# Kernel optimization log

Hardware: AMD Instinct MI355X
Metric: run time of the kernel (lower is better)

The kernel has to match this reference:

```python
"""Hybrid streaming-encoder trunk layer (Hymba-style parallel head groups).

Inputs:  x   (BATCH, SEQ, D_MODEL) float32  residual stream
         mem (BATCH, MEM_TOKENS, D_MODEL) float32  fixed memory tokens
Output:  (BATCH, SEQ, D_MODEL)

Per layer:
  h += W_out [ RWKV7_group(P_rwkv) || DiffAttn_group(P_diff) ],  P = RMSNorm(h) @ W_in
  h += MemoryCrossAttention(RMSNorm(h), RMSNorm(mem))
  h += relu(RMSNorm(h) @ W_up)^2 @ W_down
final RMSNorm.
All sequence mixers are chunk-causal (CHUNK frames per chunk).
"""
import math
import jax, jax.numpy as jnp
from jax import lax

D_MODEL = 1024
BATCH = 8
SEQ = 4096
DEPTH = 1

CHUNK = 64
Q_BLOCK = 128
MEM_TOKENS = 256
D_MIX = D_MODEL
RWKV_HEAD = 64
RWKV_WIDTH = D_MIX // 2
RWKV_HEADS = RWKV_WIDTH // RWKV_HEAD
DECAY_LORA = 64
AAA_LORA = 64
GATE_LORA = 128
RWKV_COLS = 3 * RWKV_WIDTH + DECAY_LORA + AAA_LORA + GATE_LORA
GN_EPS = 64e-5
DIFF_WIDTH = D_MIX - RWKV_WIDTH
DIFF_HEADS = 4
DIFF_VDIM = DIFF_WIDTH // DIFF_HEADS
DIFF_QKDIM = DIFF_VDIM // 2
DIFF_COLS = 3 * DIFF_WIDTH
D_IN_TOTAL = RWKV_COLS + DIFF_COLS
MEM_HEADS = 4
MEM_HEAD_DIM = D_MODEL // MEM_HEADS
D_FF = 4 * D_MODEL
RMS_EPS = 1e-5
NEG_INF = -1e30


def rms_norm(x, w, eps=RMS_EPS):
    xf = x.astype(jnp.float32)
    y = xf * lax.rsqrt(jnp.mean(jnp.square(xf), axis=-1, keepdims=True) + eps)
    return (y * w.astype(jnp.float32)).astype(x.dtype)


def rwkv7_scan(r, decay, k, v, kk, a):
    """Generalised delta-rule recurrence of RWKV-7, per head.
    S_t = S_{t-1} (diag(w_t) - kk_t^T (a_t * kk_t)) + v_t^T k_t ;  y_t = S_t r_t
    inputs (B, S, H, N) float32; state (B, H, N_v, N_k)."""
    B, S, H, N = r.shape
    xs = tuple(jnp.moveaxis(t, 1, 0) for t in (r, decay, k, v, kk, a))

    def step(state, inp):
        r_t, w_t, k_t, v_t, kk_t, a_t = inp
        sa = jnp.einsum("bhvk,bhk->bhv", state, -kk_t)
        state = (state * w_t[:, :, None, :]
                 + sa[..., None] * (kk_t * a_t)[:, :, None, :]
                 + v_t[..., None] * k_t[:, :, None, :])
        y = jnp.einsum("bhvk,bhk->bhv", state, r_t)
        return state, y

    s0 = jnp.zeros((B, H, N, N), jnp.float32)
    _, ys = lax.scan(step, s0, xs)
    return jnp.moveaxis(ys, 0, 1)


def rwkv7_group(p, mu, w0, w_dec_up, a0, a_up, g_up, k_k, k_a, r_k, lnx_w, lnx_b):
    """RWKV-7 time mixing on its column block p (B, S, RWKV_COLS)."""
    B, S, _ = p.shape
    p_prev = jnp.pad(p, ((0, 0), (1, 0), (0, 0)))[:, :-1]
    p = p + (p_prev - p) * mu
    r, k, v, wd, ad, gd = jnp.split(
        p, [RWKV_WIDTH, 2 * RWKV_WIDTH, 3 * RWKV_WIDTH,
            3 * RWKV_WIDTH + DECAY_LORA, 3 * RWKV_WIDTH + DECAY_LORA + AAA_LORA], axis=-1)
    f32 = jnp.float32
    w_log = -jax.nn.softplus(-(w0 + jnp.tanh(wd) @ w_dec_up)) - 0.5
    decay = jnp.exp(-jnp.exp(w_log.astype(f32)))
    a = jax.nn.sigmoid((a0 + ad @ a_up).astype(f32))
    g = jax.nn.sigmoid(gd) @ g_up
    heads = lambda t: t.astype(f32).reshape(B, S, RWKV_HEADS, RWKV_HEAD)
    kk = heads(k * k_k)
    kk = kk / jnp.maximum(jnp.sqrt(jnp.sum(jnp.square(kk), -1, keepdims=True)), 1e-12)
    k_mod = k.astype(f32) * (1.0 + (a - 1.0) * k_a)
    rh, kh, vh, ah, wh = heads(r), heads(k_mod), heads(v), heads(a), heads(decay)
    y = rwkv7_scan(rh, wh, kh, vh, kk, ah)
    mean = jnp.mean(y, -1, keepdims=True)
    var = jnp.mean(jnp.square(y - mean), -1, keepdims=True)
    y = ((y - mean) * lax.rsqrt(var + GN_EPS)).reshape(B, S, RWKV_WIDTH)
    y = y * lnx_w + lnx_b
    bonus = jnp.sum(rh * kh * r_k, -1, keepdims=True) * vh
    y = y + bonus.reshape(B, S, RWKV_WIDTH)
    return (y * g).astype(p.dtype)


def diff_attn_group(p, lam_q1, lam_k1, lam_q2, lam_k2, subln_w, lam_init):
    """Differential attention (NoPE, block-causal chunk mask) on p (B, S, DIFF_COLS)."""
    B, S, _ = p.shape
    q, k, v = jnp.split(p, [DIFF_WIDTH, 2 * DIFF_WIDTH], axis=-1)
    q = q.reshape(B, S, DIFF_HEADS, 2, DIFF_QKDIM)
    k = k.reshape(B, S, DIFF_HEADS, 2, DIFF_QKDIM)
    v = v.reshape(B, S, DIFF_HEADS, DIFF_VDIM)
    q1, q2 = q[..., 0, :], q[..., 1, :]
    k1, k2 = k[..., 0, :], k[..., 1, :]
    f32 = jnp.float32
    lam = (jnp.exp(jnp.sum(lam_q1 * lam_k1).astype(f32))
           - jnp.exp(jnp.sum(lam_q2 * lam_k2).astype(f32)) + lam_init)
    scale = DIFF_QKDIM ** -0.5
    outs = []
    for qb in range(S // Q_BLOCK):
        qs, qe = qb * Q_BLOCK, (qb + 1) * Q_BLOCK
        mask = (jnp.arange(qe) // CHUNK)[None, :] <= (jnp.arange(qs, qe) // CHUNK)[:, None]
        s1 = jnp.einsum("bqhd,bkhd->bhqk", q1[:, qs:qe], k1[:, :qe]).astype(f32) * scale
        s2 = jnp.einsum("bqhd,bkhd->bhqk", q2[:, qs:qe], k2[:, :qe]).astype(f32) * scale
        p1 = jax.nn.softmax(jnp.where(mask, s1, NEG_INF), axis=-1)
        p2 = jax.nn.softmax(jnp.where(mask, s2, NEG_INF), axis=-1)
        attn = (p1 - lam * p2).astype(v.dtype)
        outs.append(jnp.einsum("bhqk,bkhd->bqhd", attn, v[:, :qe]))
    o = jnp.concatenate(outs, axis=1)
    o = rms_norm(o, subln_w) * (1.0 - lam_init)
    return o.reshape(B, S, DIFF_WIDTH)


def memory_cross_attn(hn, memn, w_mq, w_mk, w_mv, w_mo):
    B, S, _ = hn.shape
    M = memn.shape[1]
    q = (hn @ w_mq).reshape(B, S, MEM_HEADS, MEM_HEAD_DIM)
    k = (memn @ w_mk).reshape(B, M, MEM_HEADS, MEM_HEAD_DIM)
    v = (memn @ w_mv).reshape(B, M, MEM_HEADS, MEM_HEAD_DIM)
    s = jnp.einsum("bshd,bmhd->bhsm", q, k).astype(jnp.float32) * (MEM_HEAD_DIM ** -0.5)
    pr = jax.nn.softmax(s, axis=-1).astype(v.dtype)
    o = jnp.einsum("bhsm,bmhd->bshd", pr, v).reshape(B, S, D_MODEL)
    return o @ w_mo


def setup_inputs(seed: int = 0) -> dict:
    key = jax.random.key(seed)
    ks = jax.random.split(key, 32)
    f32 = jnp.float32
    nrm = lambda k, shape, s: jax.random.normal(k, shape, f32) * s
    L = DEPTH
    return {
        "x": nrm(ks[0], (BATCH, SEQ, D_MODEL), 1.0),
        "mem": nrm(ks[1], (BATCH, MEM_TOKENS, D_MODEL), 1.0),
        "norm_mix_w": 1.0 + nrm(ks[2], (L, D_MODEL), 0.05),
        "w_in": nrm(ks[3], (L, D_MODEL, D_IN_TOTAL), D_MODEL ** -0.5),
        "mu_shift": jax.random.uniform(ks[4], (L, RWKV_COLS), f32),
        "w_decay0": jnp.linspace(-6.0, -1.0, RWKV_WIDTH, dtype=f32)[None] + nrm(ks[5], (L, RWKV_WIDTH), 0.1),
        "w_decay_up": nrm(ks[6], (L, DECAY_LORA, RWKV_WIDTH), 0.1),
        "a0": nrm(ks[7], (L, RWKV_WIDTH), 0.1),
        "a_up": nrm(ks[8], (L, AAA_LORA, RWKV_WIDTH), AAA_LORA ** -0.5),
        "g_up": nrm(ks[9], (L, GATE_LORA, RWKV_WIDTH), GATE_LORA ** -0.5),
        "k_k": 0.85 + nrm(ks[10], (L, RWKV_WIDTH), 0.05),
        "k_a": 1.0 + nrm(ks[11], (L, RWKV_WIDTH), 0.05),
        "r_k": nrm(ks[12], (L, RWKV_HEADS, RWKV_HEAD), 0.1),
        "lnx_w": 1.0 + nrm(ks[13], (L, RWKV_WIDTH), 0.05),
        "lnx_b": nrm(ks[14], (L, RWKV_WIDTH), 0.02),
        "lam_q1": nrm(ks[15], (L, DIFF_QKDIM), 0.1),
        "lam_k1": nrm(ks[16], (L, DIFF_QKDIM), 0.1),
        "lam_q2": nrm(ks[17], (L, DIFF_QKDIM), 0.1),
        "lam_k2": nrm(ks[18], (L, DIFF_QKDIM), 0.1),
        "subln_w": 1.0 + nrm(ks[19], (L, DIFF_VDIM), 0.05),
        "w_out": nrm(ks[20], (L, D_MIX, D_MODEL), D_MIX ** -0.5),
        "norm_mem_w": 1.0 + nrm(ks[21], (L, D_MODEL), 0.05),
        "norm_src_w": 1.0 + nrm(ks[22], (L, D_MODEL), 0.05),
        "w_mq": nrm(ks[23], (L, D_MODEL, D_MODEL), D_MODEL ** -0.5),
        "w_mk": nrm(ks[24], (L, D_MODEL, D_MODEL), D_MODEL ** -0.5),
        "w_mv": nrm(ks[25], (L, D_MODEL, D_MODEL), D_MODEL ** -0.5),
        "w_mo": nrm(ks[26], (L, D_MODEL, D_MODEL), D_MODEL ** -0.5),
        "norm_mlp_w": 1.0 + nrm(ks[27], (L, D_MODEL), 0.05),
        "w_up": nrm(ks[28], (L, D_MODEL, D_FF), D_MODEL ** -0.5),
        "w_down": nrm(ks[29], (L, D_FF, D_MODEL), D_FF ** -0.5),
        "norm_final_w": 1.0 + nrm(ks[30], (D_MODEL,), 0.05),
    }


def reference(x, mem, norm_mix_w, w_in, mu_shift, w_decay0, w_decay_up, a0, a_up, g_up,
              k_k, k_a, r_k, lnx_w, lnx_b, lam_q1, lam_k1, lam_q2, lam_k2, subln_w, w_out,
              norm_mem_w, norm_src_w, w_mq, w_mk, w_mv, w_mo, norm_mlp_w, w_up, w_down,
              norm_final_w):
    h = x
    for l in range(DEPTH):
        lam_init = 0.8 - 0.6 * math.exp(-0.3 * l)
        proj = rms_norm(h, norm_mix_w[l]) @ w_in[l]
        p_rwkv, p_diff = proj[..., :RWKV_COLS], proj[..., RWKV_COLS:]
        y_rwkv = rwkv7_group(p_rwkv, mu_shift[l], w_decay0[l], w_decay_up[l], a0[l], a_up[l],
                             g_up[l], k_k[l], k_a[l], r_k[l], lnx_w[l], lnx_b[l])
        y_diff = diff_attn_group(p_diff, lam_q1[l], lam_k1[l], lam_q2[l], lam_k2[l],
                                 subln_w[l], lam_init)
        h = h + jnp.concatenate([y_rwkv, y_diff], axis=-1) @ w_out[l]
        h = h + memory_cross_attn(rms_norm(h, norm_mem_w[l]), rms_norm(mem, norm_src_w[l]),
                                  w_mq[l], w_mk[l], w_mv[l], w_mo[l])
        hn = rms_norm(h, norm_mlp_w[l])
        h = h + jnp.square(jax.nn.relu(hn @ w_up[l])) @ w_down[l]
    return rms_norm(h, norm_final_w)
```

## Files before the change

### kernel.hip

```cpp
#include <hip/hip_runtime.h>
#include <hip/hip_cooperative_groups.h>
#include <cstdio>
namespace cg = cooperative_groups;

#define DI __device__ __forceinline__
typedef unsigned short u16;
using bf16x8 = __attribute__((ext_vector_type(8))) short;
using f32x4 = __attribute__((ext_vector_type(4))) float;
using u16x4 = __attribute__((ext_vector_type(4))) unsigned short;

constexpr int T_TOK = 32768, SEQ = 4096, DM = 1024;
constexpr long MiB = 1024L * 1024L;

DI u16 f2bf(float x) { unsigned u = __float_as_uint(x); u += 0x7fffu + ((u >> 16) & 1u); return (u16)(u >> 16); }
DI float bf2f(u16 h) { return __uint_as_float(((unsigned)h) << 16); }
DI float wave_sum(float v) {
#pragma unroll
  for (int o = 32; o > 0; o >>= 1) v += __shfl_xor(v, o);
  return v;
}
DI f32x4 mfma16(bf16x8 a, bf16x8 b, f32x4 c) { return __builtin_amdgcn_mfma_f32_16x16x32_bf16(a, b, c, 0, 0, 0); }
DI u16x4 pack4(f32x4 v) { u16x4 r; r[0] = f2bf(v[0]); r[1] = f2bf(v[1]); r[2] = f2bf(v[2]); r[3] = f2bf(v[3]); return r; }

struct Params {
  const float *x, *mem, *norm_mix_w, *w_in, *mu, *w0, *w_dec_up, *a0, *a_up, *g_up, *k_k, *k_a, *r_k, *lnx_w, *lnx_b;
  const float *lam_q1, *lam_k1, *lam_q2, *lam_k2, *subln_w, *w_out, *norm_mem_w, *norm_src_w, *w_mq, *w_mk, *w_mv, *w_mo;
  const float *norm_mlp_w, *w_up, *w_down, *norm_final_w;
  float* out;
  u16 *wt_in, *wt_out, *wt_mq, *wt_mk, *wt_mv, *wt_mo, *wt_up, *wt_down, *wt_dec, *wt_a, *wt_g;
  u16 *xn, *pr, *qkd, *vt, *hid, *mix, *qmem, *memn, *kmem, *vtmem, *lora_in;
  float* e_buf; u16 *asig, *gbuf;
  u16 *c_mp, *c_yh, *c_nc, *c_y0; float* c_gc;
};

DI void transpose_w(const float* __restrict__ W, u16* __restrict__ Wt, int K, int N, int bid, int nb, char* smem) {
  float(*tile)[65] = (float(*)[65])smem;
  const int tid = threadIdx.x;
  const int tn = N / 64, nt = (K / 64) * tn;
  for (int t = bid; t < nt; t += nb) {
    const int k0 = (t / tn) * 64, n0 = (t % tn) * 64;
#pragma unroll
    for (int i = 0; i < 4; ++i) {
      const int r = (tid >> 4) + i * 16, c = (tid & 15) * 4;
      const float4 v = *(const float4*)(W + (long)(k0 + r) * N + n0 + c);
      tile[r][c] = v.x; tile[r][c + 1] = v.y; tile[r][c + 2] = v.z; tile[r][c + 3] = v.w;
    }
    __syncthreads();
#pragma unroll
    for (int i = 0; i < 2; ++i) {
      const int c = tid + i * 256, n = c >> 3, kk = (c & 7) * 8;
      uint4 o;
      o.x = f2bf(tile[kk][n]) | ((unsigned)f2bf(tile[kk + 1][n]) << 16);
      o.y = f2bf(tile[kk + 2][n]) | ((unsigned)f2bf(tile[kk + 3][n]) << 16);
      o.z = f2bf(tile[kk + 4][n]) | ((unsigned)f2bf(tile[kk + 5][n]) << 16);
      o.w = f2bf(tile[kk + 6][n]) | ((unsigned)f2bf(tile[kk + 7][n]) << 16);
// ... 13 lines not shown
    float ss = 0.f;
#pragma unroll
    for (int i = 0; i < 4; ++i) {
      v[i] = p[lane + i * 64];
      ss += v[i].x * v[i].x + v[i].y * v[i].y + v[i].z * v[i].z + v[i].w * v[i].w;
    }
    ss = wave_sum(ss);
    const float rs = rsqrtf(ss * (1.f / 1024.f) + 1e-5f);
#pragma unroll
    for (int i = 0; i < 4; ++i) {
      const float4 wv = ((const float4*)w)[lane + i * 64];
      f32x4 y;
      y[0] = v[i].x * rs * wv.x; y[1] = v[i].y * rs * wv.y; y[2] = v[i].z * rs * wv.z; y[3] = v[i].w * rs * wv.w;
      if (BF) {
        *(u16x4*)((u16*)outp + (long)row * 1024 + (lane + i * 64) * 4) = pack4(y);
      } else {
        *(f32x4*)((float*)outp + (long)row * 1024 + (lane + i * 64) * 4) = y;
      }
    }
  }
}

constexpr int GBM = 128, GBN = 128, GBK = 64, GLD = 72;
template <class Epi>
DI void gemm_phase(const u16* __restrict__ A, int lda, const u16* __restrict__ Bt, int ldb, int M, int N, int K, Epi epi,
                   int bid, int nb, char* smem) {
  u16* sA = (u16*)smem;
  u16* sB = sA + 2 * GBM * GLD;
  const int tid = threadIdx.x, lane = tid & 63, wid = tid >> 6, wr = wid >> 1, wc = wid & 1;
  const int fr = lane & 15, fq = lane >> 4;
  const int ntn = N / GBN, ntiles = (M / GBM) * ntn, nk = K / GBK;
  const int lrow = tid >> 3, lkc = (tid & 7) * 8;
  for (int tile = bid; tile < ntiles; tile += nb) {
    const int tm = tile / ntn, tn = tile % ntn;
    const u16* Ag = A + (long)(tm * GBM + lrow) * lda + lkc;
    const u16* Bg = Bt + (long)(tn * GBN + lrow) * ldb + lkc;
    f32x4 acc[4][4];
#pragma unroll
    for (int m = 0; m < 4; ++m)
#pragma unroll
      for (int n = 0; n < 4; ++n) acc[m][n] = (f32x4){0.f, 0.f, 0.f, 0.f};
    uint4 ra[4], rb[4];
#pragma unroll
    for (int i = 0; i < 4; ++i) {
      ra[i] = *(const uint4*)(Ag + (long)(i * 32) * lda);
      rb[i] = *(const uint4*)(Bg + (long)(i * 32) * ldb);
    }
#pragma unroll
    for (int i = 0; i < 4; ++i) {
      *(uint4*)(sA + (lrow + i * 32) * GLD + lkc) = ra[i];
      *(uint4*)(sB + (lrow + i * 32) * GLD + lkc) = rb[i];
    }
    __syncthreads();
    for (int kt = 0; kt < nk; ++kt) {
      if (kt + 1 < nk) {
#pragma unroll
        for (int i = 0; i < 4; ++i) {
          ra[i] = *(const uint4*)(Ag + (long)(i * 32) * lda + (kt + 1) * GBK);
          rb[i] = *(const uint4*)(Bg + (long)(i * 32) * ldb + (kt + 1) * GBK);
        }
      }
      const u16* a_s = sA + (kt & 1) * GBM * GLD;
      const u16* b_s = sB + (kt & 1) * GBN * GLD;
#pragma unroll
      for (int ks = 0; ks < 2; ++ks) {
        bf16x8 af[4], bfr[4];
#pragma unroll
        for (int m = 0; m < 4; ++m) af[m] = *(const bf16x8*)(a_s + (wr * 64 + m * 16 + fr) * GLD + ks * 32 + fq * 8);
#pragma unroll
        for (int n = 0; n < 4; ++n) bfr[n] = *(const bf16x8*)(b_s + (wc * 64 + n * 16 + fr) * GLD + ks * 32 + fq * 8);
#pragma unroll
        for (int m = 0; m < 4; ++m)
#pragma unroll
          for (int n = 0; n < 4; ++n) acc[m][n] = mfma16(bfr[n], af[m], acc[m][n]);
      }
      if (kt + 1 < nk) {
        u16* a_d = sA + ((kt + 1) & 1) * GBM * GLD;
        u16* b_d = sB + ((kt + 1) & 1) * GBN * GLD;
#pragma unroll
        for (int i = 0; i < 4; ++i) {
          *(uint4*)(a_d + (lrow + i * 32) * GLD + lkc) = ra[i];
          *(uint4*)(b_d + (lrow + i * 32) * GLD + lkc) = rb[i];
        }
      }
      __syncthreads();
    }
#pragma unroll
    for (int m = 0; m < 4; ++m)
#pragma unroll
      for (int n = 0; n < 4; ++n)
        epi(tm * GBM + wr * 64 + m * 16 + fr, tn * GBN + wc * 64 + n * 16 + fq * 4, acc[m][n]);
  }
}

struct EpiWin {
  u16 *pr, *qkd, *vt;
  DI void operator()(int row, int col, f32x4 v) const {
    if (col < 1792) {
      *(u16x4*)(pr + (long)row * 1792 + col) = pack4(v);
    } else if (col < 2816) {
      *(u16x4*)(qkd + (long)row * 1024 + (col - 1792)) = pack4(v);
    } else {
      const int b = row >> 12, s = row & 4095, c = col - 2816;
#pragma unroll
      for (int j = 0; j < 4; ++j) vt[((long)(b * 512 + c + j)) * 4096 + s] = f2bf(v[j]);
    }
  }
};
struct EpiBf16 {
  u16* o; int ld;
  DI void operator()(int row, int col, f32x4 v) const { *(u16x4*)(o + (long)row * ld + col) = pack4(v); }
};
struct EpiVtMem {
  u16* o;
// ... 417 lines not shown
        n = mfma16(bhF[ks], u0F, n);
        n = mfma16(khF[ks], vF, n);
        yy = mfma16(w1F, pbF[ks], yy);
        yz = mfma16(u0F, pbF[ks], yz);
        yz = mfma16(vF, pkF[ks], yz);
      }
      yy += unpack4(*(const u16x4*)(S3 + trow * RLD + nt * 16 + fq * 4));
      *(u16x4*)(mp + trow * 64 + nt * 16 + fq * 4) = pack4(m);
      *(u16x4*)(yh + trow * 64 + nt * 16 + fq * 4) = pack4(yy);
      *(u16x4*)(nc + ((wid * 4 + nt) * 64 + lane) * 4) = pack4(n);
      *(u16x4*)(y0 + ((wid * 4 + nt) * 64 + lane) * 4) = pack4(yz);
    }
  }
}

DI bf16x8 ldperm(const u16* rowp, int ks, int fq) {
  const u16x4 lo = *(const u16x4*)(rowp + ks * 32 + fq * 4);
  const u16x4 hi = *(const u16x4*)(rowp + ks * 32 + 16 + fq * 4);
  bf16x8 r;
#pragma unroll
  for (int j = 0; j < 4; ++j) { r[j] = (short)lo[j]; r[4 + j] = (short)hi[j]; }
  return r;
}
DI void rwkv_state_pass(const Params& p, int bh_in) {
  const int bh = __builtin_amdgcn_readfirstlane(bh_in);
  const int lane = threadIdx.x & 63, fr = lane & 15, fq = lane >> 4;
  const int b = bh >> 3, h = bh & 7;
  f32x4 hacc[4][4];
#pragma unroll
  for (int i = 0; i < 4; ++i)
#pragma unroll
    for (int j = 0; j < 4; ++j) hacc[i][j] = ZERO4;
  const int fo = fr * 64 + fq * 4;
  const int lo4 = lane * 4;
  const int to = fr * 512 + h * 64 + fq * 4;
  const int mo = fr * 1024 + h * 64 + fq * 4;
#pragma unroll 1
  for (int c = 0; c < 64; ++c) {
    const long tile = (long)bh * 64 + c;
    const u16* mp = p.c_mp + tile * 4096;
    const u16* yh = p.c_yh + tile * 4096;
    const u16* nc = p.c_nc + tile * 4096;
    const u16* y0 = p.c_y0 + tile * 4096;
    const float* gc = p.c_gc + tile * 64;
    const long tg0 = (long)b * 4096 + c * 64;
    const u16* bvp = p.asig + tg0 * 512;
    const u16* ggp = p.gbuf + tg0 * 512;
    u16* mxp = p.mix + tg0 * 1024;
    bf16x8 hf[2][4];
#pragma unroll
    for (int ks = 0; ks < 2; ++ks)
#pragma unroll
      for (int vt = 0; vt < 4; ++vt)
#pragma unroll
        for (int j = 0; j < 4; ++j) {
          hf[ks][vt][j] = (short)f2bf(hacc[2 * ks][vt][j]);
          hf[ks][vt][4 + j] = (short)f2bf(hacc[2 * ks + 1][vt][j]);
        }
#pragma unroll
    for (int tt = 0; tt < 4; ++tt) {
      bf16x8 yF[2];
#pragma unroll
      for (int ks = 0; ks < 2; ++ks) {
        const u16x4 lo = *(const u16x4*)(yh + fo + tt * 1024 + ks * 32);
        const u16x4 hi = *(const u16x4*)(yh + fo + tt * 1024 + ks * 32 + 16);
#pragma unroll
        for (int j = 0; j < 4; ++j) { yF[ks][j] = (short)lo[j]; yF[ks][4 + j] = (short)hi[j]; }
      }
      f32x4 y[4];
      float sum = 0.f;
#pragma unroll
      for (int vt = 0; vt < 4; ++vt) {
        y[vt] = unpack4(*(const u16x4*)(y0 + lo4 + (tt * 4 + vt) * 256));
#pragma unroll
        for (int ks = 0; ks < 2; ++ks) y[vt] = mfma16(hf[ks][vt], yF[ks], y[vt]);
        sum += y[vt][0] + y[vt][1] + y[vt][2] + y[vt][3];
      }
      sum += __shfl_xor(sum, 16); sum += __shfl_xor(sum, 32);
      const float mean = sum * (1.f / 64.f);
      float sq = 0.f;
#pragma unroll
      for (int vt = 0; vt < 4; ++vt)
#pragma unroll
        for (int jj = 0; jj < 4; ++jj) { y[vt][jj] -= mean; sq += y[vt][jj] * y[vt][jj]; }
      sq += __shfl_xor(sq, 16); sq += __shfl_xor(sq, 32);
      const float rstd = rsqrtf(sq * (1.f / 64.f) + 64e-5f);
#pragma unroll
      for (int vt = 0; vt < 4; ++vt) {
        const f32x4 bv = unpack4(*(const u16x4*)(bvp + to + tt * 16 * 512 + vt * 16));
        const f32x4 g = unpack4(*(const u16x4*)(ggp + to + tt * 16 * 512 + vt * 16));
        const float4 lw = *(const float4*)(p.lnx_w + h * 64 + vt * 16 + fq * 4), lb = *(const float4*)(p.lnx_b + h * 64 + vt * 16 + fq * 4);
        f32x4 o;
        o[0] = (y[vt][0] * rstd * lw.x + lb.x + bv[0]) * g[0];
        o[1] = (y[vt][1] * rstd * lw.y + lb.y + bv[1]) * g[1];
        o[2] = (y[vt][2] * rstd * lw.z + lb.z + bv[2]) * g[2];
        o[3] = (y[vt][3] * rstd * lw.w + lb.w + bv[3]) * g[3];
        *(u16x4*)(mxp + mo + tt * 16 * 1024 + vt * 16) = pack4(o);
      }
      asm volatile("" ::: "memory");
    }
#pragma unroll
    for (int it = 0; it < 4; ++it) {
      bf16x8 mF[2];
#pragma unroll
      for (int ks = 0; ks < 2; ++ks) {
        const u16x4 lo = *(const u16x4*)(mp + fo + it * 1024 + ks * 32);
        const u16x4 hi = *(const u16x4*)(mp + fo + it * 1024 + ks * 32 + 16);
#pragma unroll
        for (int j = 0; j < 4; ++j) { mF[ks][j] = (short)lo[j]; mF[ks][4 + j] = (short)hi[j]; }
      }
      const float4 g4 = *(const float4*)(gc + it * 16 + fq * 4);
#pragma unroll
      for (int vt = 0; vt < 4; ++vt) {
        const f32x4 nn = unpack4(*(const u16x4*)(nc + lo4 + (it * 4 + vt) * 256));
        f32x4 a;
        a[0] = hacc[it][vt][0] * g4.x + nn[0]; a[1] = hacc[it][vt][1] * g4.y + nn[1];
        a[2] = hacc[it][vt][2] * g4.z + nn[2]; a[3] = hacc[it][vt][3] * g4.w + nn[3];
#pragma unroll
        for (int ks = 0; ks < 2; ++ks) a = mfma16(mF[ks], hf[ks][vt], a);
        hacc[it][vt] = a;
      }
      asm volatile("" ::: "memory");
    }
  }
}

template <int DQK, int DV, int NMAP, bool DIFF>
DI void attn_tile(const u16* __restrict__ Q, long q_stride, const u16* __restrict__ Kg, long k_stride,
                  const u16* __restrict__ Vtg, long vt_stride, int nkt, float scale, u16* __restrict__ Out, long o_stride,
                  float lam, const float* __restrict__ subw, char* smem) {
  constexpr int KW = NMAP * DQK, KLD = KW + 8, VLD = 72;
  u16* Ks = (u16*)smem;
  u16* Vs = Ks + 64 * KLD;
  const int tid = threadIdx.x, lane = tid & 63, wid = tid >> 6, fr = lane & 15, fq = lane >> 4;
  bf16x8 qf[NMAP][DQK / 32];
#pragma unroll
  for (int m = 0; m < NMAP; ++m)
#pragma unroll
    for (int ks = 0; ks < DQK / 32; ++ks)
      qf[m][ks] = *(const bf16x8*)(Q + (long)(wid * 16 + fr) * q_stride + m * DQK + ks * 32 + fq * 8);
  f32x4 o[NMAP][DV / 16];
  float mrun[NMAP], lrun[NMAP];
#pragma unroll
  for (int m = 0; m < NMAP; ++m) {
    mrun[m] = -1e30f; lrun[m] = 0.f;
// ... 84 lines not shown
#pragma unroll
    for (int dt = 0; dt < DV / 16; ++dt) {
      f32x4 r;
#pragma unroll
      for (int j = 0; j < 4; ++j) r[j] = o[0][dt][j] * rstd * subw[dt * 16 + fq * 4 + j];
      *(u16x4*)(orow + dt * 16 + fq * 4) = pack4(r);
    }
  } else {
#pragma unroll
    for (int dt = 0; dt < DV / 16; ++dt) {
      f32x4 r = o[0][dt] * linv[0];
      *(u16x4*)(orow + dt * 16 + fq * 4) = pack4(r);
    }
  }
}

constexpr int SMEM_BYTES = 80 * 1024;

__global__ void __launch_bounds__(256, 2) fwd_megakernel(Params p) {
  cg::grid_group grid = cg::this_grid();
  __shared__ __attribute__((aligned(16))) char smem[SMEM_BYTES];
  const int bid = blockIdx.x, nb = gridDim.x;

  transpose_w(p.w_in, p.wt_in, 1024, 3328, bid, nb, smem);
  transpose_w(p.w_out, p.wt_out, 1024, 1024, bid, nb, smem);
  transpose_w(p.w_mq, p.wt_mq, 1024, 1024, bid, nb, smem);
  transpose_w(p.w_mk, p.wt_mk, 1024, 1024, bid, nb, smem);
  transpose_w(p.w_mv, p.wt_mv, 1024, 1024, bid, nb, smem);
  transpose_w(p.w_mo, p.wt_mo, 1024, 1024, bid, nb, smem);
  transpose_w(p.w_up, p.wt_up, 1024, 4096, bid, nb, smem);
  transpose_w(p.w_down, p.wt_down, 4096, 1024, bid, nb, smem);
  transpose_w(p.w_dec_up, p.wt_dec, 64, 512, bid, nb, smem);
  transpose_w(p.a_up, p.wt_a, 64, 512, bid, nb, smem);
  transpose_w(p.g_up, p.wt_g, 128, 512, bid, nb, smem);
  rmsnorm_phase<true>(p.x, p.norm_mix_w, p.xn, T_TOK, bid, nb);
  rmsnorm_phase<true>(p.mem, p.norm_src_w, p.memn, 2048, bid, nb);
  grid.sync();

  gemm_phase(p.xn, 1024, p.wt_in, 1024, T_TOK, 3328, 1024, EpiWin{p.pr, p.qkd, p.vt}, bid, nb, smem);
  gemm_phase(p.memn, 1024, p.wt_mk, 1024, 2048, 1024, 1024, EpiBf16{p.kmem, 1024}, bid, nb, smem);
  gemm_phase(p.memn, 1024, p.wt_mv, 1024, 2048, 1024, 1024, EpiVtMem{p.vtmem}, bid, nb, smem);
  grid.sync();

  rwkv_prep_phase(p, bid, nb);
  grid.sync();

  gemm_phase(p.lora_in, 256, p.wt_dec, 64, T_TOK, 512, 64, EpiDecay{p.e_buf, p.w0}, bid, nb, smem);
  gemm_phase(p.lora_in + 64, 256, p.wt_a, 64, T_TOK, 512, 64, EpiASig{p.asig, p.a0}, bid, nb, smem);
  gemm_phase(p.lora_in + 128, 256, p.wt_g, 128, T_TOK, 512, 128, EpiBf16{p.gbuf, 512}, bid, nb, smem);
  grid.sync();

  for (int tile = bid; tile < 4096; tile += nb) rwkv_chunk_prep(p, tile, smem);
  grid.sync();
  if (bid < 16) {
    rwkv_state_pass(p, bid * 4 + (threadIdx.x >> 6));
  } else {
    float d1 = 0.f, d2 = 0.f;
    for (int i = 0; i < 64; ++i) { d1 += p.lam_q1[i] * p.lam_k1[i]; d2 += p.lam_q2[i] * p.lam_k2[i]; }
    const float lam = __expf(d1) - __expf(d2) + 0.2f;
    for (int idx = bid - 16; idx < 2048; idx += nb - 16) {
      const int qc = 63 - (idx >> 5), bh = idx & 31, b = bh >> 2, h = bh & 3;
      const long tq = (long)b * 4096 + qc * 64;
      attn_tile<64, 128, 2, true>(p.qkd + tq * 1024 + h * 128, 1024, p.qkd + (long)b * 4096 * 1024 + 512 + h * 128, 1024,
                                  p.vt + (long)(b * 512 + h * 128) * 4096, 4096, qc + 1, 0.125f,
                                  p.mix + tq * 1024 + 512 + h * 128, 1024, lam, p.subln_w, smem);
    }
  }
  grid.sync();

  gemm_phase(p.mix, 1024, p.wt_out, 1024, T_TOK, 1024, 1024, EpiResX{p.out, p.x}, bid, nb, smem);
  grid.sync();
  rmsnorm_phase<true>(p.out, p.norm_mem_w, p.xn, T_TOK, bid, nb);
  grid.sync();
  gemm_phase(p.xn, 1024, p.wt_mq, 1024, T_TOK, 1024, 1024, EpiBf16{p.qmem, 1024}, bid, nb, smem);
  grid.sync();
  for (int idx = bid; idx < 2048; idx += nb) {
    const int tt = idx >> 2, h = idx & 3;
    const long t0 = (long)tt * 64;
    const int b = (int)(t0 >> 12);
    attn_tile<256, 256, 1, false>(p.qmem + t0 * 1024 + h * 256, 1024, p.kmem + (long)b * 256 * 1024 + h * 256, 1024,
                                  p.vtmem + (long)(b * 1024 + h * 256) * 256, 256, 4, 0.0625f,
                                  p.mix + t0 * 1024 + h * 256, 1024, 0.f, p.subln_w, smem);
  }
  grid.sync();
  gemm_phase(p.mix, 1024, p.wt_mo, 1024, T_TOK, 1024, 1024, EpiResAcc{p.out}, bid, nb, smem);
  grid.sync();
  rmsnorm_phase<true>(p.out, p.norm_mlp_w, p.xn, T_TOK, bid, nb);
  grid.sync();
  gemm_phase(p.xn, 1024, p.wt_up, 1024, T_TOK, 4096, 1024, EpiRelu2{p.hid}, bid, nb, smem);
  grid.sync();
  gemm_phase(p.hid, 4096, p.wt_down, 4096, T_TOK, 1024, 4096, EpiResAcc{p.out}, bid, nb, smem);
  grid.sync();
  rmsnorm_phase<false>(p.out, p.norm_final_w, p.out, T_TOK, bid, nb);
}

extern "C" void kernel_launch(void* const* d_in, const int* in_sizes, int n_in, void* d_out, int out_size, void* d_ws,
                              size_t ws_size, hipStream_t stream) {
  static int grid_blocks = 0;
  if (!grid_blocks) {
    int dev = 0, cus = 0, per_cu = 0;
    hipGetDevice(&dev);
    hipDeviceGetAttribute(&cus, hipDeviceAttributeMultiprocessorCount, dev);
    hipOccupancyMaxActiveBlocksPerMultiprocessor(&per_cu, fwd_megakernel, 256, 0);
    if (per_cu > 2) per_cu = 2;
    if (per_cu < 1) per_cu = 1;
    grid_blocks = cus * per_cu;
  }
  Params p{};
  const float* const* in = (const float* const*)d_in;
  p.x = in[0]; p.mem = in[1]; p.norm_mix_w = in[2]; p.w_in = in[3]; p.mu = in[4]; p.w0 = in[5]; p.w_dec_up = in[6];
  p.a0 = in[7]; p.a_up = in[8]; p.g_up = in[9]; p.k_k = in[10]; p.k_a = in[11]; p.r_k = in[12]; p.lnx_w = in[13];
  p.lnx_b = in[14]; p.lam_q1 = in[15]; p.lam_k1 = in[16]; p.lam_q2 = in[17]; p.lam_k2 = in[18]; p.subln_w = in[19];
  p.w_out = in[20]; p.norm_mem_w = in[21]; p.norm_src_w = in[22]; p.w_mq = in[23]; p.w_mk = in[24]; p.w_mv = in[25];
  p.w_mo = in[26]; p.norm_mlp_w = in[27]; p.w_up = in[28]; p.w_down = in[29]; p.norm_final_w = in[30];
// ... 9 lines not shown
  p.wt_mo = wbase + o; o += 1024L * 1024;
  p.wt_up = wbase + o; o += 4096L * 1024;
  p.wt_down = wbase + o; o += 4096L * 1024;
  p.wt_dec = wbase + o; o += 512L * 64;
  p.wt_a = wbase + o; o += 512L * 64;
  p.wt_g = wbase + o; o += 512L * 128;
  p.xn = (u16*)(ws + 34 * MiB);
  char* big = ws + 98 * MiB;
  p.pr = (u16*)big;
  p.qkd = (u16*)(big + 112 * MiB);
  p.vt = (u16*)(big + 176 * MiB);
  p.hid = (u16*)big;
  p.mix = (u16*)(ws + 354 * MiB);
  p.qmem = (u16*)(ws + 418 * MiB);
  p.memn = (u16*)(ws + 482 * MiB);
  p.kmem = (u16*)(ws + 486 * MiB);
  p.vtmem = (u16*)(ws + 490 * MiB);
  p.lora_in = (u16*)(ws + 494 * MiB);
  p.e_buf = (float*)d_out;
  p.asig = (u16*)((char*)d_out + 64 * MiB);
  p.gbuf = (u16*)((char*)d_out + 96 * MiB);
  p.c_mp = p.xn; p.c_yh = p.xn + 4096L * 4096;
  p.c_nc = p.qmem; p.c_y0 = p.qmem + 4096L * 4096;
  p.c_gc = (float*)p.lora_in;
  void* args[] = {&p};
  hipError_t e = hipLaunchCooperativeKernel((void*)fwd_megakernel, dim3(grid_blocks), dim3(256), args, 0, stream);
  if (e != hipSuccess) fprintf(stderr, "cooperative launch failed: %s (grid %d)\n", hipGetErrorString(e), grid_blocks);
}
```

Before: 4.478 ms.

## Restructure GEMM scheduling, RWKV state pass, and diff-attention work distribution

The GEMM phase now maps tiles by XCD-aware grouping for L2 locality, unrolls the double-buffered K loop with named registers, and writes the transposed V block through shared memory with coalesced stores. The RWKV state pass moves from one wave per head to one block per head, with four waves splitting the value tiles and chunk data prefetched into double-buffered LDS, and layer-norm stats reduced across waves. Diff-attention tiles are handed out through an atomic counter so blocks that finish the state pass can pick up attention work, replacing the static split. Together these target GEMM cache misses, the serial state-pass latency, and load imbalance, at the cost of more LDS use and a workspace counter that must be reset each launch.

```diff
diff --git a/kernel.hip b/kernel.hip
--- a/kernel.hip
+++ b/kernel.hip
@@ -31,6 +31,7 @@
   u16 *xn, *pr, *qkd, *vt, *hid, *mix, *qmem, *memn, *kmem, *vtmem, *lora_in;
   float* e_buf; u16 *asig, *gbuf;
   u16 *c_mp, *c_yh, *c_nc, *c_y0; float* c_gc;
+  int* counter;
 };
 
 DI void transpose_w(const float* __restrict__ W, u16* __restrict__ Wt, int K, int N, int bid, int nb, char* smem) {
@@ -90,74 +91,97 @@
 }
 
 constexpr int GBM = 128, GBN = 128, GBK = 64, GLD = 72;
-template <class Epi>
+template <int VT_FROM, class Epi>
 DI void gemm_phase(const u16* __restrict__ A, int lda, const u16* __restrict__ Bt, int ldb, int M, int N, int K, Epi epi,
-                   int bid, int nb, char* smem) {
+                   int bid, int nb, char* smem, u16* vt_out = nullptr) {
   u16* sA = (u16*)smem;
   u16* sB = sA + 2 * GBM * GLD;
   const int tid = threadIdx.x, lane = tid & 63, wid = tid >> 6, wr = wid >> 1, wc = wid & 1;
   const int fr = lane & 15, fq = lane >> 4;
-  const int ntn = N / GBN, ntiles = (M / GBM) * ntn, nk = K / GBK;
+  const int ntm = M / GBM, ntn = N / GBN, nk = K / GBK;
   const int lrow = tid >> 3, lkc = (tid & 7) * 8;
-  for (int tile = bid; tile < ntiles; tile += nb) {
-    const int tm = tile / ntn, tn = tile % ntn;
-    const u16* Ag = A + (long)(tm * GBM + lrow) * lda + lkc;
-    const u16* Bg = Bt + (long)(tn * GBN + lrow) * ldb + lkc;
+  const int xcd = bid & 7, li = bid >> 3, nli = nb >> 3;
+  const int mx = (ntm - xcd + 7) >> 3, total = mx * ntn;
+  for (int s = li; s < total; s += nli) {
+    const int pf = s / (mx * 8), rem = s - pf * mx * 8;
+    const int pw = min(8, ntn - pf * 8);
+    const int tm = (rem / pw) * 8 + xcd, tn = pf * 8 + rem % pw;
+    const u16* Ag = A + (long)(tm * GBM) * lda;
+    const u16* Bg = Bt + (long)(tn * GBN) * ldb;
+    const unsigned voA = (unsigned)(lrow * lda + lkc), voB = (unsigned)(lrow * ldb + lkc);
     f32x4 acc[4][4];
 #pragma unroll
     for (int m = 0; m < 4; ++m)
 #pragma unroll
       for (int n = 0; n < 4; ++n) acc[m][n] = (f32x4){0.f, 0.f, 0.f, 0.f};
-    uint4 ra[4], rb[4];
-#pragma unroll
-    for (int i = 0; i < 4; ++i) {
-      ra[i] = *(const uint4*)(Ag + (long)(i * 32) * lda);
-      rb[i] = *(const uint4*)(Bg + (long)(i * 32) * ldb);
-    }
-#pragma unroll
-    for (int i = 0; i < 4; ++i) {
-      *(uint4*)(sA + (lrow + i * 32) * GLD + lkc) = ra[i];
-      *(uint4*)(sB + (lrow + i * 32) * GLD + lkc) = rb[i];
-    }
-    __syncthreads();
-    for (int kt = 0; kt < nk; ++kt) {
-      if (kt + 1 < nk) {
-#pragma unroll
-        for (int i = 0; i < 4; ++i) {
-          ra[i] = *(const uint4*)(Ag + (long)(i * 32) * lda + (kt + 1) * GBK);
-          rb[i] = *(const uint4*)(Bg + (long)(i * 32) * ldb + (kt + 1) * GBK);
-        }
-      }
-      const u16* a_s = sA + (kt & 1) * GBM * GLD;
-      const u16* b_s = sB + (kt & 1) * GBN * GLD;
-#pragma unroll
-      for (int ks = 0; ks < 2; ++ks) {
-        bf16x8 af[4], bfr[4];
-#pragma unroll
-        for (int m = 0; m < 4; ++m) af[m] = *(const bf16x8*)(a_s + (wr * 64 + m * 16 + fr) * GLD + ks * 32 + fq * 8);
-#pragma unroll
-        for (int n = 0; n < 4; ++n) bfr[n] = *(const bf16x8*)(b_s + (wc * 64 + n * 16 + fr) * GLD + ks * 32 + fq * 8);
-#pragma unroll
-        for (int m = 0; m < 4; ++m)
-#pragma unroll
-          for (int n = 0; n < 4; ++n) acc[m][n] = mfma16(bfr[n], af[m], acc[m][n]);
-      }
-      if (kt + 1 < nk) {
-        u16* a_d = sA + ((kt + 1) & 1) * GBM * GLD;
-        u16* b_d = sB + ((kt + 1) & 1) * GBN * GLD;
-#pragma unroll
-        for (int i = 0; i < 4; ++i) {
-          *(uint4*)(a_d + (lrow + i * 32) * GLD + lkc) = ra[i];
-          *(uint4*)(b_d + (lrow + i * 32) * GLD + lkc) = rb[i];
-        }
-      }
+    uint4 ra0_0, ra0_1, ra0_2, ra0_3, rb0_0, rb0_1, rb0_2, rb0_3, ra1_0, ra1_1, ra1_2, ra1_3, rb1_0, rb1_1, rb1_2, rb1_3;
+#define G_LOAD1(RA, RB, KT, I)                                                     \
+  RA##_##I = *(const uint4*)((Ag + ((long)(I * 32) * lda + (KT) * GBK)) + voA);    \
+  RB##_##I = *(const uint4*)((Bg + ((long)(I * 32) * ldb + (KT) * GBK)) + voB);
+#define G_LOAD(RA, RB, KT) G_LOAD1(RA, RB, KT, 0) G_LOAD1(RA, RB, KT, 1) G_LOAD1(RA, RB, KT, 2) G_LOAD1(RA, RB, KT, 3)
+#define G_STORE1(RA, RB, BUF, I)                                                   \
+  *(uint4*)(sA + (BUF) * GBM * GLD + (lrow + I * 32) * GLD + lkc) = RA##_##I;      \
+  *(uint4*)(sB + (BUF) * GBN * GLD + (lrow + I * 32) * GLD + lkc) = RB##_##I;
+#define G_STORE(RA, RB, BUF) G_STORE1(RA, RB, BUF, 0) G_STORE1(RA, RB, BUF, 1) G_STORE1(RA, RB, BUF, 2) G_STORE1(RA, RB, BUF, 3)
+#define G_COMPUTE(BUF)                                                             \
+  {                                                                                \
+    const u16* a_s = sA + (BUF) * GBM * GLD;                                       \
+    const u16* b_s = sB + (BUF) * GBN * GLD;                                       \
+    _Pragma("unroll") for (int ks = 0; ks < 2; ++ks) {                             \
+      bf16x8 af[4], bfr[4];                                                        \
+      _Pragma("unroll") for (int m = 0; m < 4; ++m)                                \
+        af[m] = *(const bf16x8*)(a_s + (wr * 64 + m * 16 + fr) * GLD + ks * 32 + fq * 8);  \
+      _Pragma("unroll") for (int n = 0; n < 4; ++n)                                \
+        bfr[n] = *(const bf16x8*)(b_s + (wc * 64 + n * 16 + fr) * GLD + ks * 32 + fq * 8); \
+      _Pragma("unroll") for (int m = 0; m < 4; ++m)                                \
+        _Pragma("unroll") for (int n = 0; n < 4; ++n) acc[m][n] = mfma16(bfr[n], af[m], acc[m][n]); \
+    }                                                                              \
+  }
+    G_LOAD(ra0, rb0, 0);
+    if (nk > 1) { G_LOAD(ra1, rb1, 1); }
+    G_STORE(ra0, rb0, 0);
+    __syncthreads();
+    for (int kt = 0; kt < nk; kt += 2) {
+      if (kt + 2 < nk) { G_LOAD(ra0, rb0, kt + 2); }
+      G_COMPUTE(0);
+      if (kt + 1 < nk) { G_STORE(ra1, rb1, 1); }
       __syncthreads();
-    }
-#pragma unroll
-    for (int m = 0; m < 4; ++m)
-#pragma unroll
-      for (int n = 0; n < 4; ++n)
-        epi(tm * GBM + wr * 64 + m * 16 + fr, tn * GBN + wc * 64 + n * 16 + fq * 4, acc[m][n]);
+      if (kt + 1 >= nk) break;
+      if (kt + 3 < nk) { G_LOAD(ra1, rb1, kt + 3); }
+      G_COMPUTE(1);
+      if (kt + 2 < nk) { G_STORE(ra0, rb0, 0); }
+      __syncthreads();
+    }
+#undef G_LOAD
+#undef G_STORE
+#undef G_LOAD1
+#undef G_STORE1
+#undef G_COMPUTE
+    if (VT_FROM >= 0 && tn >= VT_FROM) {
+      constexpr int TLD = 136;
+      u16* Tt = (u16*)smem;
+#pragma unroll
+      for (int m = 0; m < 4; ++m)
+#pragma unroll
+        for (int n = 0; n < 4; ++n)
+#pragma unroll
+          for (int j = 0; j < 4; ++j)
+            Tt[(wc * 64 + n * 16 + fq * 4 + j) * TLD + wr * 64 + m * 16 + fr] = f2bf(acc[m][n][j]);
+      __syncthreads();
+      const int colL = tid >> 1, half = tid & 1;
+      const int row0 = tm * GBM, b = row0 >> 12, s0 = (row0 & 4095) + half * 64;
+      const int c = (tn - VT_FROM) * GBN + colL;
+      u16* dst = vt_out + ((long)(b * 512 + c)) * 4096 + s0;
+#pragma unroll
+      for (int i = 0; i < 8; ++i) *(uint4*)(dst + i * 8) = *(const uint4*)(Tt + colL * TLD + half * 64 + i * 8);
+      __syncthreads();
+    } else {
+#pragma unroll
+      for (int m = 0; m < 4; ++m)
+#pragma unroll
+        for (int n = 0; n < 4; ++n)
+          epi(tm * GBM + wr * 64 + m * 16 + fr, tn * GBN + wc * 64 + n * 16 + fq * 4, acc[m][n]);
+    }
   }
 }
 
@@ -621,105 +645,130 @@
   for (int j = 0; j < 4; ++j) { r[j] = (short)lo[j]; r[4 + j] = (short)hi[j]; }
   return r;
 }
-DI void rwkv_state_pass(const Params& p, int bh_in) {
-  const int bh = __builtin_amdgcn_readfirstlane(bh_in);
-  const int lane = threadIdx.x & 63, fr = lane & 15, fq = lane >> 4;
+DI void rwkv_state_pass(const Params& p, int bh, char* smem) {
+  const int tid = threadIdx.x, lane = tid & 63, wid = tid >> 6, fr = lane & 15, fq = lane >> 4;
   const int b = bh >> 3, h = bh & 7;
-  f32x4 hacc[4][4];
-#pragma unroll
-  for (int i = 0; i < 4; ++i)
-#pragma unroll
-    for (int j = 0; j < 4; ++j) hacc[i][j] = ZERO4;
-  const int fo = fr * 64 + fq * 4;
-  const int lo4 = lane * 4;
-  const int to = fr * 512 + h * 64 + fq * 4;
-  const int mo = fr * 1024 + h * 64 + fq * 4;
+  constexpr int BUFB = 2 * SLOT * 2 + 2 * 8192;
+  float* gcs = (float*)(smem + 2 * BUFB);
+  float* stats = gcs + 128;
+  f32x4 hacc[4];
+#pragma unroll
+  for (int i = 0; i < 4; ++i) hacc[i] = ZERO4;
+  const int cb = h * 64 + wid * 16 + fq * 4;
+  const float4 lw = *(const float4*)(p.lnx_w + cb), lb = *(const float4*)(p.lnx_b + cb);
+  const int lrow = tid >> 3, lcol = (tid & 7) * 8;
+  uint4 pm0, pm1, py0, py1, pn0, pn1, pz0, pz1;
+  float pregc = 0.f;
+  __syncthreads();
+  {
+    const long tile = (long)bh * 64;
+    const u16 *mp = p.c_mp + tile * 4096, *yh = p.c_yh + tile * 4096, *nc = p.c_nc + tile * 4096, *y0 = p.c_y0 + tile * 4096;
+    pm0 = *(const uint4*)(mp + lrow * 64 + lcol); pm1 = *(const uint4*)(mp + (lrow + 32) * 64 + lcol);
+    py0 = *(const uint4*)(yh + lrow * 64 + lcol); py1 = *(const uint4*)(yh + (lrow + 32) * 64 + lcol);
+    pn0 = *(const uint4*)(nc + tid * 8); pn1 = *(const uint4*)(nc + (tid + 256) * 8);
+    pz0 = *(const uint4*)(y0 + tid * 8); pz1 = *(const uint4*)(y0 + (tid + 256) * 8);
+    if (tid < 64) pregc = p.c_gc[tile * 64 + tid];
+    u16* bf = (u16*)smem;
+    *(uint4*)(bf + lrow * RLD + lcol) = pm0; *(uint4*)(bf + (lrow + 32) * RLD + lcol) = pm1;
+    *(uint4*)(bf + SLOT + lrow * RLD + lcol) = py0; *(uint4*)(bf + SLOT + (lrow + 32) * RLD + lcol) = py1;
+    *(uint4*)(bf + 2 * SLOT + tid * 8) = pn0; *(uint4*)(bf + 2 * SLOT + (tid + 256) * 8) = pn1;
+    *(uint4*)(bf + 2 * SLOT + 4096 + tid * 8) = pz0; *(uint4*)(bf + 2 * SLOT + 4096 + (tid + 256) * 8) = pz1;
+    if (tid < 64) gcs[tid] = pregc;
+  }
+  __syncthreads();
 #pragma unroll 1
   for (int c = 0; c < 64; ++c) {
-    const long tile = (long)bh * 64 + c;
-    const u16* mp = p.c_mp + tile * 4096;
-    const u16* yh = p.c_yh + tile * 4096;
-    const u16* nc = p.c_nc + tile * 4096;
-    const u16* y0 = p.c_y0 + tile * 4096;
-    const float* gc = p.c_gc + tile * 64;
+    const int cur = c & 1;
+    if (c + 1 < 64) {
+      const long tile = (long)bh * 64 + c + 1;
+      const u16 *mp = p.c_mp + tile * 4096, *yh = p.c_yh + tile * 4096, *nc = p.c_nc + tile * 4096, *y0 = p.c_y0 + tile * 4096;
+      pm0 = *(const uint4*)(mp + lrow * 64 + lcol); pm1 = *(const uint4*)(mp + (lrow + 32) * 64 + lcol);
+      py0 = *(const uint4*)(yh + lrow * 64 + lcol); py1 = *(const uint4*)(yh + (lrow + 32) * 64 + lcol);
+      pn0 = *(const uint4*)(nc + tid * 8); pn1 = *(const uint4*)(nc + (tid + 256) * 8);
+      pz0 = *(const uint4*)(y0 + tid * 8); pz1 = *(const uint4*)(y0 + (tid + 256) * 8);
+      if (tid < 64) pregc = p.c_gc[tile * 64 + tid];
+    }
     const long tg0 = (long)b * 4096 + c * 64;
-    const u16* bvp = p.asig + tg0 * 512;
-    const u16* ggp = p.gbuf + tg0 * 512;
-    u16* mxp = p.mix + tg0 * 1024;
-    bf16x8 hf[2][4];
+    u16x4 bvr[4], gr[4];
+#pragma unroll
+    for (int tt = 0; tt < 4; ++tt) {
+      bvr[tt] = *(const u16x4*)(p.asig + (tg0 + tt * 16 + fr) * 512 + cb);
+      gr[tt] = *(const u16x4*)(p.gbuf + (tg0 + tt * 16 + fr) * 512 + cb);
+    }
+    const u16* bf = (const u16*)(smem + cur * BUFB);
+    const u16 *Lmp = bf, *Lyh = bf + SLOT, *Lnc = bf + 2 * SLOT, *Ly0 = bf + 2 * SLOT + 4096;
+    bf16x8 hf[2];
 #pragma unroll
     for (int ks = 0; ks < 2; ++ks)
 #pragma unroll
-      for (int vt = 0; vt < 4; ++vt)
-#pragma unroll
-        for (int j = 0; j < 4; ++j) {
-          hf[ks][vt][j] = (short)f2bf(hacc[2 * ks][vt][j]);
-          hf[ks][vt][4 + j] = (short)f2bf(hacc[2 * ks + 1][vt][j]);
-        }
+      for (int j = 0; j < 4; ++j) {
+        hf[ks][j] = (short)f2bf(hacc[2 * ks][j]);
+        hf[ks][4 + j] = (short)f2bf(hacc[2 * ks + 1][j]);
+      }
+    f32x4 y[4];
 #pragma unroll
     for (int tt = 0; tt < 4; ++tt) {
-      bf16x8 yF[2];
+      y[tt] = unpack4(*(const u16x4*)(Ly0 + ((tt * 4 + wid) * 64 + lane) * 4));
 #pragma unroll
       for (int ks = 0; ks < 2; ++ks) {
-        const u16x4 lo = *(const u16x4*)(yh + fo + tt * 1024 + ks * 32);
-        const u16x4 hi = *(const u16x4*)(yh + fo + tt * 1024 + ks * 32 + 16);
-#pragma unroll
-        for (int j = 0; j < 4; ++j) { yF[ks][j] = (short)lo[j]; yF[ks][4 + j] = (short)hi[j]; }
-      }
-      f32x4 y[4];
-      float sum = 0.f;
-#pragma unroll
-      for (int vt = 0; vt < 4; ++vt) {
-        y[vt] = unpack4(*(const u16x4*)(y0 + lo4 + (tt * 4 + vt) * 256));
-#pragma unroll
-        for (int ks = 0; ks < 2; ++ks) y[vt] = mfma16(hf[ks][vt], yF[ks], y[vt]);
-        sum += y[vt][0] + y[vt][1] + y[vt][2] + y[vt][3];
-      }
-      sum += __shfl_xor(sum, 16); sum += __shfl_xor(sum, 32);
-      const float mean = sum * (1.f / 64.f);
-      float sq = 0.f;
-#pragma unroll
-      for (int vt = 0; vt < 4; ++vt)
-#pragma unroll
-        for (int jj = 0; jj < 4; ++jj) { y[vt][jj] -= mean; sq += y[vt][jj] * y[vt][jj]; }
-      sq += __shfl_xor(sq, 16); sq += __shfl_xor(sq, 32);
-      const float rstd = rsqrtf(sq * (1.f / 64.f) + 64e-5f);
-#pragma unroll
-      for (int vt = 0; vt < 4; ++vt) {
-        const f32x4 bv = unpack4(*(const u16x4*)(bvp + to + tt * 16 * 512 + vt * 16));
-        const f32x4 g = unpack4(*(const u16x4*)(ggp + to + tt * 16 * 512 + vt * 16));
-        const float4 lw = *(const float4*)(p.lnx_w + h * 64 + vt * 16 + fq * 4), lb = *(const float4*)(p.lnx_b + h * 64 + vt * 16 + fq * 4);
-        f32x4 o;
-        o[0] = (y[vt][0] * rstd * lw.x + lb.x + bv[0]) * g[0];
-        o[1] = (y[vt][1] * rstd * lw.y + lb.y + bv[1]) * g[1];
-        o[2] = (y[vt][2] * rstd * lw.z + lb.z + bv[2]) * g[2];
-        o[3] = (y[vt][3] * rstd * lw.w + lb.w + bv[3]) * g[3];
-        *(u16x4*)(mxp + mo + tt * 16 * 1024 + vt * 16) = pack4(o);
-      }
-      asm volatile("" ::: "memory");
+        const u16x4 lo = *(const u16x4*)(Lyh + (tt * 16 + fr) * RLD + ks * 32 + fq * 4);
+        const u16x4 hi = *(const u16x4*)(Lyh + (tt * 16 + fr) * RLD + ks * 32 + 16 + fq * 4);
+        bf16x8 yF;
+#pragma unroll
+        for (int j = 0; j < 4; ++j) { yF[j] = (short)lo[j]; yF[4 + j] = (short)hi[j]; }
+        y[tt] = mfma16(hf[ks], yF, y[tt]);
+      }
+      float s1 = y[tt][0] + y[tt][1] + y[tt][2] + y[tt][3];
+      float s2 = y[tt][0] * y[tt][0] + y[tt][1] * y[tt][1] + y[tt][2] * y[tt][2] + y[tt][3] * y[tt][3];
+      s1 += __shfl_xor(s1, 16); s1 += __shfl_xor(s1, 32);
+      s2 += __shfl_xor(s2, 16); s2 += __shfl_xor(s2, 32);
+      if (fq == 0) *(float2*)(stats + ((cur * 4 + wid) * 64 + tt * 16 + fr) * 2) = make_float2(s1, s2);
     }
 #pragma unroll
     for (int it = 0; it < 4; ++it) {
-      bf16x8 mF[2];
+      const f32x4 nn = unpack4(*(const u16x4*)(Lnc + ((it * 4 + wid) * 64 + lane) * 4));
+      const float4 g4 = *(const float4*)(gcs + cur * 64 + it * 16 + fq * 4);
+      f32x4 a;
+      a[0] = hacc[it][0] * g4.x + nn[0]; a[1] = hacc[it][1] * g4.y + nn[1];
+      a[2] = hacc[it][2] * g4.z + nn[2]; a[3] = hacc[it][3] * g4.w + nn[3];
 #pragma unroll
       for (int ks = 0; ks < 2; ++ks) {
-        const u16x4 lo = *(const u16x4*)(mp + fo + it * 1024 + ks * 32);
-        const u16x4 hi = *(const u16x4*)(mp + fo + it * 1024 + ks * 32 + 16);
-#pragma unroll
-        for (int j = 0; j < 4; ++j) { mF[ks][j] = (short)lo[j]; mF[ks][4 + j] = (short)hi[j]; }
-      }
-      const float4 g4 = *(const float4*)(gc + it * 16 + fq * 4);
-#pragma unroll
-      for (int vt = 0; vt < 4; ++vt) {
-        const f32x4 nn = unpack4(*(const u16x4*)(nc + lo4 + (it * 4 + vt) * 256));
-        f32x4 a;
-        a[0] = hacc[it][vt][0] * g4.x + nn[0]; a[1] = hacc[it][vt][1] * g4.y + nn[1];
-        a[2] = hacc[it][vt][2] * g4.z + nn[2]; a[3] = hacc[it][vt][3] * g4.w + nn[3];
-#pragma unroll
-        for (int ks = 0; ks < 2; ++ks) a = mfma16(mF[ks], hf[ks][vt], a);
-        hacc[it][vt] = a;
-      }
-      asm volatile("" ::: "memory");
+        const u16x4 lo = *(const u16x4*)(Lmp + (it * 16 + fr) * RLD + ks * 32 + fq * 4);
+        const u16x4 hi = *(const u16x4*)(Lmp + (it * 16 + fr) * RLD + ks * 32 + 16 + fq * 4);
+        bf16x8 mF;
+#pragma unroll
+        for (int j = 0; j < 4; ++j) { mF[j] = (short)lo[j]; mF[4 + j] = (short)hi[j]; }
+        a = mfma16(mF, hf[ks], a);
+      }
+      hacc[it] = a;
+    }
+    if (c + 1 < 64) {
+      u16* nb_ = (u16*)(smem + (cur ^ 1) * BUFB);
+      *(uint4*)(nb_ + lrow * RLD + lcol) = pm0; *(uint4*)(nb_ + (lrow + 32) * RLD + lcol) = pm1;
+      *(uint4*)(nb_ + SLOT + lrow * RLD + lcol) = py0; *(uint4*)(nb_ + SLOT + (lrow + 32) * RLD + lcol) = py1;
+      *(uint4*)(nb_ + 2 * SLOT + tid * 8) = pn0; *(uint4*)(nb_ + 2 * SLOT + (tid + 256) * 8) = pn1;
+      *(uint4*)(nb_ + 2 * SLOT + 4096 + tid * 8) = pz0; *(uint4*)(nb_ + 2 * SLOT + 4096 + (tid + 256) * 8) = pz1;
+      if (tid < 64) gcs[(cur ^ 1) * 64 + tid] = pregc;
+    }
+    __syncthreads();
+#pragma unroll
+    for (int tt = 0; tt < 4; ++tt) {
+      float s1 = 0.f, s2 = 0.f;
+#pragma unroll
+      for (int w = 0; w < 4; ++w) {
+        const float2 st = *(const float2*)(stats + ((cur * 4 + w) * 64 + tt * 16 + fr) * 2);
+        s1 += st.x; s2 += st.y;
+      }
+      const float mean = s1 * (1.f / 64.f);
+      const float var = fmaxf(s2 * (1.f / 64.f) - mean * mean, 0.f);
+      const float rstd = rsqrtf(var + 64e-5f);
+      const f32x4 bv = unpack4(bvr[tt]), g = unpack4(gr[tt]);
+      f32x4 o;
+      o[0] = ((y[tt][0] - mean) * rstd * lw.x + lb.x + bv[0]) * g[0];
+      o[1] = ((y[tt][1] - mean) * rstd * lw.y + lb.y + bv[1]) * g[1];
+      o[2] = ((y[tt][2] - mean) * rstd * lw.z + lb.z + bv[2]) * g[2];
+      o[3] = ((y[tt][3] - mean) * rstd * lw.w + lb.w + bv[3]) * g[3];
+      *(u16x4*)(p.mix + (tg0 + tt * 16 + fr) * 1024 + cb) = pack4(o);
     }
   }
 }
@@ -850,6 +899,7 @@
   __shared__ __attribute__((aligned(16))) char smem[SMEM_BYTES];
   const int bid = blockIdx.x, nb = gridDim.x;
 
+  if (bid == 0 && threadIdx.x == 0) *p.counter = 0;
   transpose_w(p.w_in, p.wt_in, 1024, 3328, bid, nb, smem);
   transpose_w(p.w_out, p.wt_out, 1024, 1024, bid, nb, smem);
   transpose_w(p.w_mq, p.wt_mq, 1024, 1024, bid, nb, smem);
@@ -865,28 +915,33 @@
   rmsnorm_phase<true>(p.mem, p.norm_src_w, p.memn, 2048, bid, nb);
   grid.sync();
 
-  gemm_phase(p.xn, 1024, p.wt_in, 1024, T_TOK, 3328, 1024, EpiWin{p.pr, p.qkd, p.vt}, bid, nb, smem);
-  gemm_phase(p.memn, 1024, p.wt_mk, 1024, 2048, 1024, 1024, EpiBf16{p.kmem, 1024}, bid, nb, smem);
-  gemm_phase(p.memn, 1024, p.wt_mv, 1024, 2048, 1024, 1024, EpiVtMem{p.vtmem}, bid, nb, smem);
+  gemm_phase<22>(p.xn, 1024, p.wt_in, 1024, T_TOK, 3328, 1024, EpiWin{p.pr, p.qkd, p.vt}, bid, nb, smem, p.vt);
+  gemm_phase<-1>(p.memn, 1024, p.wt_mk, 1024, 2048, 1024, 1024, EpiBf16{p.kmem, 1024}, bid, nb, smem);
+  gemm_phase<-1>(p.memn, 1024, p.wt_mv, 1024, 2048, 1024, 1024, EpiVtMem{p.vtmem}, bid, nb, smem);
   grid.sync();
 
   rwkv_prep_phase(p, bid, nb);
   grid.sync();
 
-  gemm_phase(p.lora_in, 256, p.wt_dec, 64, T_TOK, 512, 64, EpiDecay{p.e_buf, p.w0}, bid, nb, smem);
-  gemm_phase(p.lora_in + 64, 256, p.wt_a, 64, T_TOK, 512, 64, EpiASig{p.asig, p.a0}, bid, nb, smem);
-  gemm_phase(p.lora_in + 128, 256, p.wt_g, 128, T_TOK, 512, 128, EpiBf16{p.gbuf, 512}, bid, nb, smem);
+  gemm_phase<-1>(p.lora_in, 256, p.wt_dec, 64, T_TOK, 512, 64, EpiDecay{p.e_buf, p.w0}, bid, nb, smem);
+  gemm_phase<-1>(p.lora_in + 64, 256, p.wt_a, 64, T_TOK, 512, 64, EpiASig{p.asig, p.a0}, bid, nb, smem);
+  gemm_phase<-1>(p.lora_in + 128, 256, p.wt_g, 128, T_TOK, 512, 128, EpiBf16{p.gbuf, 512}, bid, nb, smem);
   grid.sync();
 
   for (int tile = bid; tile < 4096; tile += nb) rwkv_chunk_prep(p, tile, smem);
   grid.sync();
-  if (bid < 16) {
-    rwkv_state_pass(p, bid * 4 + (threadIdx.x >> 6));
-  } else {
+  if (bid < 64) rwkv_state_pass(p, bid, smem);
+  {
     float d1 = 0.f, d2 = 0.f;
     for (int i = 0; i < 64; ++i) { d1 += p.lam_q1[i] * p.lam_k1[i]; d2 += p.lam_q2[i] * p.lam_k2[i]; }
     const float lam = __expf(d1) - __expf(d2) + 0.2f;
-    for (int idx = bid - 16; idx < 2048; idx += nb - 16) {
+    int* qidx = (int*)(smem + SMEM_BYTES - 16);
+    for (;;) {
+      __syncthreads();
+      if (threadIdx.x == 0) *qidx = atomicAdd(p.counter, 1);
+      __syncthreads();
+      const int idx = *qidx;
+      if (idx >= 2048) break;
       const int qc = 63 - (idx >> 5), bh = idx & 31, b = bh >> 2, h = bh & 3;
       const long tq = (long)b * 4096 + qc * 64;
       attn_tile<64, 128, 2, true>(p.qkd + tq * 1024 + h * 128, 1024, p.qkd + (long)b * 4096 * 1024 + 512 + h * 128, 1024,
@@ -896,11 +951,11 @@
   }
   grid.sync();
 
-  gemm_phase(p.mix, 1024, p.wt_out, 1024, T_TOK, 1024, 1024, EpiResX{p.out, p.x}, bid, nb, smem);
+  gemm_phase<-1>(p.mix, 1024, p.wt_out, 1024, T_TOK, 1024, 1024, EpiResX{p.out, p.x}, bid, nb, smem);
   grid.sync();
   rmsnorm_phase<true>(p.out, p.norm_mem_w, p.xn, T_TOK, bid, nb);
   grid.sync();
-  gemm_phase(p.xn, 1024, p.wt_mq, 1024, T_TOK, 1024, 1024, EpiBf16{p.qmem, 1024}, bid, nb, smem);
+  gemm_phase<-1>(p.xn, 1024, p.wt_mq, 1024, T_TOK, 1024, 1024, EpiBf16{p.qmem, 1024}, bid, nb, smem);
   grid.sync();
   for (int idx = bid; idx < 2048; idx += nb) {
     const int tt = idx >> 2, h = idx & 3;
@@ -911,13 +966,13 @@
                                   p.mix + t0 * 1024 + h * 256, 1024, 0.f, p.subln_w, smem);
   }
   grid.sync();
-  gemm_phase(p.mix, 1024, p.wt_mo, 1024, T_TOK, 1024, 1024, EpiResAcc{p.out}, bid, nb, smem);
+  gemm_phase<-1>(p.mix, 1024, p.wt_mo, 1024, T_TOK, 1024, 1024, EpiResAcc{p.out}, bid, nb, smem);
   grid.sync();
   rmsnorm_phase<true>(p.out, p.norm_mlp_w, p.xn, T_TOK, bid, nb);
   grid.sync();
-  gemm_phase(p.xn, 1024, p.wt_up, 1024, T_TOK, 4096, 1024, EpiRelu2{p.hid}, bid, nb, smem);
-  grid.sync();
-  gemm_phase(p.hid, 4096, p.wt_down, 4096, T_TOK, 1024, 4096, EpiResAcc{p.out}, bid, nb, smem);
+  gemm_phase<-1>(p.xn, 1024, p.wt_up, 1024, T_TOK, 4096, 1024, EpiRelu2{p.hid}, bid, nb, smem);
+  grid.sync();
+  gemm_phase<-1>(p.hid, 4096, p.wt_down, 4096, T_TOK, 1024, 4096, EpiResAcc{p.out}, bid, nb, smem);
   grid.sync();
   rmsnorm_phase<false>(p.out, p.norm_final_w, p.out, T_TOK, bid, nb);
 }
@@ -973,6 +1028,7 @@
   p.gbuf = (u16*)((char*)d_out + 96 * MiB);
   p.c_mp = p.xn; p.c_yh = p.xn + 4096L * 4096;
   p.c_nc = p.qmem; p.c_y0 = p.qmem + 4096L * 4096;
+  p.counter = (int*)(ws + 511 * MiB);
   p.c_gc = (float*)p.lora_in;
   void* args[] = {&p};
   hipError_t e = hipLaunchCooperativeKernel((void*)fwd_megakernel, dim3(grid_blocks), dim3(256), args, 0, stream);
```

After: 3.725 ms. 1.2x faster.
